# Kernel tuning notes

Measured on AMD Instinct MI355X. Metric: run time of the kernel, lower is better.

Reference implementation:

```python
import math
import jax, jax.numpy as jnp
from jax import lax


D_MODEL = 1024
BATCH = 16
SEQ = 2048
DEPTH = 2
DEC_BATCH = 8
DEC_SEQ = 8192

D_PLE = 256
RW_HEADS = 8
RW_HEAD_DIM = 64
RW_WIDTH = RW_HEADS * RW_HEAD_DIM
W_LORA = 64
A_LORA = 64
RW_CONV_COLS = 3 * RW_WIDTH + 2 * W_LORA + A_LORA
DA_HEADS = 4
DA_QK_DIM = 64
DA_V_DIM = 2 * DA_QK_DIM
DA_WIDTH = DA_HEADS * DA_V_DIM
MIX_WIDTH = RW_WIDTH + DA_WIDTH
IN_COLS = RW_CONV_COLS + RW_WIDTH + 4 * DA_WIDTH
CONV_WIDTH = 3
Q_BLOCK = 128
NORM_EPS = 1e-6
LN_X_EPS = 64e-5
KK_EPS = 1e-12
ALIBI_MAX_BIAS = 8.0


def rmsnorm(x, g, eps=NORM_EPS):
    xf = x.astype(jnp.float32)
    y = xf * lax.rsqrt(jnp.mean(xf * xf, axis=-1, keepdims=True) + eps)
    return (y * g.astype(jnp.float32)).astype(x.dtype)


def centred_conv(x, w, b):
    pad = CONV_WIDTH // 2
    S = x.shape[1]
    xp = jnp.pad(x, ((0, 0), (pad, pad), (0, 0)))
    out = b
    for i in range(CONV_WIDTH):
        out = out + xp[:, i:i + S] * w[i]
    return out


def both_dirs(t):
    tm = jnp.moveaxis(t, 1, 0)
    return jnp.stack([tm, tm[::-1]], axis=1)


def rwkv7_mixer(c, w0, w_up, a0, a_up, k_k, k_a, r_k, ln_g, ln_b):
    f32 = jnp.float32
    B, S, _ = c.shape
    H, N = RW_HEADS, RW_HEAD_DIM
    o = 3 * RW_WIDTH
    r = c[..., :RW_WIDTH].astype(f32).reshape(B, S, H, N)
    k = c[..., RW_WIDTH:2 * RW_WIDTH].astype(f32).reshape(B, S, H, N)
    v = c[..., 2 * RW_WIDTH:o].astype(f32).reshape(B, S, H, N)
    zw = c[..., o:o + 2 * W_LORA].astype(f32).reshape(B, S, 2, W_LORA)
    za = c[..., o + 2 * W_LORA:].astype(f32)
    w_logit = w0.astype(f32) + jnp.einsum('bsdr,drc->bsdc', jnp.tanh(zw), w_up.astype(f32))
    decay = jnp.exp(-jnp.exp(-jax.nn.softplus(-w_logit) - 0.5)).reshape(B, S, 2, H, N)
    a = jax.nn.sigmoid(a0.astype(f32) + za @ a_up.astype(f32)).reshape(B, S, H, N)
    kk = k * k_k.astype(f32).reshape(H, N)
    kk = kk * lax.rsqrt(jnp.sum(kk * kk, axis=-1, keepdims=True) + KK_EPS)
    k = k * (1.0 + (a - 1.0) * k_a.astype(f32).reshape(H, N))
    dtm = jnp.moveaxis(decay, 1, 0)
    w_s = jnp.stack([dtm[:, :, 0], dtm[::-1, :, 1]], axis=1)
    xs = (both_dirs(r), w_s, both_dirs(k), both_dirs(v), both_dirs(-kk), both_dirs(kk * a))

    def step(state, inp):
        r_t, w_t, k_t, v_t, a_t, b_t = inp
        sa = jnp.einsum('dbhij,dbhj->dbhi', state, a_t)
        state = (state * w_t[..., None, :] + sa[..., :, None] * b_t[..., None, :]
                 + v_t[..., :, None] * k_t[..., None, :])
        y_t = jnp.einsum('dbhij,dbhj->dbhi', state, r_t)
        return state, y_t

    state0 = jnp.zeros((2, B, H, N, N), f32)
    _, ys = lax.scan(step, state0, xs)
    y = jnp.moveaxis(ys[:, 0] + ys[::-1, 1], 0, 1)
    mu = jnp.mean(y, axis=-1, keepdims=True)
    var = jnp.mean(jnp.square(y - mu), axis=-1, keepdims=True)
    y = ((y - mu) * lax.rsqrt(var + LN_X_EPS) * ln_g.astype(f32).reshape(H, N)
         + ln_b.astype(f32).reshape(H, N))
    bonus = jnp.sum(r * k * r_k.astype(f32), axis=-1, keepdims=True) * v
    return (y + bonus).reshape(B, S, RW_WIDTH)


def diff_attention_mixer(q, k, v, q_norm, k_norm, lam_vec, subln, lam_init):
    f32 = jnp.float32
    B, S, _ = q.shape
    H, d, dv = DA_HEADS, DA_QK_DIM, DA_V_DIM
    q = rmsnorm(q.reshape(B, S, H, 2, d), q_norm) * (d ** -0.5)
    k = rmsnorm(k.reshape(B, S, H, 2, d), k_norm)
    v = v.reshape(B, S, H, dv)
    lv = lam_vec.astype(f32)
    lam = jnp.exp(jnp.sum(lv[0] * lv[1])) - jnp.exp(jnp.sum(lv[2] * lv[3])) + lam_init
    slopes = 2.0 ** (-ALIBI_MAX_BIAS * jnp.arange(1, H + 1, dtype=f32) / H)
    nb = S // Q_BLOCK
    q_blocks = jnp.moveaxis(q.reshape(B, nb, Q_BLOCK, H, 2, d), 1, 0)
    starts = jnp.arange(nb, dtype=jnp.int32) * Q_BLOCK
    kpos = jnp.arange(S, dtype=jnp.int32)

    def attend(args):
        qb, q0 = args
        s = jnp.einsum('bqhmd,bkhmd->bhmqk', qb, k, preferred_element_type=f32)
        qpos = q0 + jnp.arange(Q_BLOCK, dtype=jnp.int32)
        dist = jnp.abs(qpos[:, None] - kpos[None, :]).astype(f32)
        s = s - slopes[None, :, None, None, None] * dist
        pr = jax.nn.softmax(s, axis=-1)
        att = pr[:, :, 0] - lam * pr[:, :, 1]
        return jnp.einsum('bhqk,bkhe->bqhe', att.astype(v.dtype), v)

    o = lax.map(attend, (q_blocks, starts))
    o = jnp.moveaxis(o, 0, 1).reshape(B, S, H, dv)
    o = rmsnorm(o, subln) * (1.0 - lam_init)
    return o.reshape(B, S, DA_WIDTH)


def hybrid_layer(h, p_i, lam_init, prm):
    u = rmsnorm(h, prm['norm_pre'])
    proj = u @ prm['w_in']
    o0 = RW_CONV_COLS
    o1 = o0 + RW_WIDTH
    o2 = o1 + DA_WIDTH
    o3 = o2 + DA_WIDTH
    o4 = o3 + DA_WIDTH
    c = centred_conv(proj[..., :o0], prm['rw_conv_w'], prm['rw_conv_b'])
    y_rw = rwkv7_mixer(c, prm['rw_w0'], prm['rw_w_up'], prm['rw_a0'], prm['rw_a_up'],
                       prm['rw_k_k'], prm['rw_k_a'], prm['rw_r_k'], prm['rw_ln_g'], prm['rw_ln_b'])
    y_rw = y_rw.astype(h.dtype) * jax.nn.silu(proj[..., o0:o1])
    y_da = diff_attention_mixer(proj[..., o1:o2], proj[..., o2:o3], proj[..., o3:o4],
                                prm['da_q_norm'], prm['da_k_norm'], prm['da_lambda'],
                                prm['da_subln'], lam_init)
    y_da = y_da.astype(h.dtype) * jax.nn.silu(proj[..., o4:])
    h = h + jnp.concatenate([y_rw, y_da], axis=-1) @ prm['w_out']
    e = rmsnorm(p_i @ prm['ple_proj'], prm['ple_norm'])
    gate = jax.nn.sigmoid(h @ prm['ple_gate_w'] + prm['ple_gate_b'])
    return h + gate * e


def run_trunk(x, p, params):
    h = x
    for i in range(DEPTH):
        prm = {name: arr[i] for name, arr in params.items()}
        lam_init = 0.8 - 0.6 * math.exp(-0.3 * i)
        h = hybrid_layer(h, p[i], lam_init, prm)
    return h


def setup_inputs(seed: int = 0) -> dict:
    key = jax.random.key(seed)
    ks = jax.random.split(key, 32)
    f32 = jnp.float32

    def nrm(k, shape, s):
        return s * jax.random.normal(k, shape, f32)

    return {
        'x_prompt': nrm(ks[0], (BATCH, SEQ, D_MODEL), 1.0),
        'x_sample': nrm(ks[1], (DEC_BATCH, DEC_SEQ, D_MODEL), 1.0),
        'p_prompt': nrm(ks[2], (DEPTH, BATCH, SEQ, D_PLE), 1.0),
        'p_sample': nrm(ks[3], (DEPTH, DEC_BATCH, DEC_SEQ, D_PLE), 1.0),
        'norm_pre': 1.0 + nrm(ks[4], (DEPTH, D_MODEL), 0.05),
        'w_in': nrm(ks[5], (DEPTH, D_MODEL, IN_COLS), D_MODEL ** -0.5),
        'w_out': nrm(ks[6], (DEPTH, MIX_WIDTH, D_MODEL), MIX_WIDTH ** -0.5),
        'rw_conv_w': jnp.array([0.25, 1.0, 0.25], f32)[None, :, None]
                     + nrm(ks[7], (DEPTH, CONV_WIDTH, RW_CONV_COLS), 0.05),
        'rw_conv_b': nrm(ks[8], (DEPTH, RW_CONV_COLS), 0.01),
        'rw_w0': nrm(ks[9], (DEPTH, 2, RW_WIDTH), 1.0) - 0.5,
        'rw_w_up': nrm(ks[10], (DEPTH, 2, W_LORA, RW_WIDTH), 0.5 * W_LORA ** -0.5),
        'rw_a0': nrm(ks[11], (DEPTH, RW_WIDTH), 0.1),
        'rw_a_up': nrm(ks[12], (DEPTH, A_LORA, RW_WIDTH), 0.5 * A_LORA ** -0.5),
        'rw_k_k': 0.85 + nrm(ks[13], (DEPTH, RW_WIDTH), 0.05),
        'rw_k_a': 1.0 + nrm(ks[14], (DEPTH, RW_WIDTH), 0.05),
        'rw_r_k': nrm(ks[15], (DEPTH, RW_HEADS, RW_HEAD_DIM), 0.1),
        'rw_ln_g': 1.0 + nrm(ks[16], (DEPTH, RW_WIDTH), 0.05),
        'rw_ln_b': nrm(ks[17], (DEPTH, RW_WIDTH), 0.01),
        'da_q_norm': 1.0 + nrm(ks[18], (DEPTH, 2, DA_QK_DIM), 0.05),
        'da_k_norm': 1.0 + nrm(ks[19], (DEPTH, 2, DA_QK_DIM), 0.05),
        'da_lambda': nrm(ks[20], (DEPTH, 4, DA_QK_DIM), 0.1),
        'da_subln': 1.0 + nrm(ks[21], (DEPTH, DA_V_DIM), 0.05),
        'ple_proj': nrm(ks[22], (DEPTH, D_PLE, D_MODEL), D_PLE ** -0.5),
        'ple_norm': 1.0 + nrm(ks[23], (DEPTH, D_MODEL), 0.05),
        'ple_gate_w': nrm(ks[24], (DEPTH, D_MODEL, D_MODEL), D_MODEL ** -0.5),
        'ple_gate_b': nrm(ks[25], (DEPTH, D_MODEL), 0.01),
    }


def reference(x_prompt, x_sample, p_prompt, p_sample, norm_pre, w_in, w_out,
              rw_conv_w, rw_conv_b, rw_w0, rw_w_up, rw_a0, rw_a_up, rw_k_k, rw_k_a, rw_r_k,
              rw_ln_g, rw_ln_b, da_q_norm, da_k_norm, da_lambda, da_subln,
              ple_proj, ple_norm, ple_gate_w, ple_gate_b):
    params = dict(norm_pre=norm_pre, w_in=w_in, w_out=w_out,
                  rw_conv_w=rw_conv_w, rw_conv_b=rw_conv_b, rw_w0=rw_w0, rw_w_up=rw_w_up,
                  rw_a0=rw_a0, rw_a_up=rw_a_up, rw_k_k=rw_k_k, rw_k_a=rw_k_a, rw_r_k=rw_r_k,
                  rw_ln_g=rw_ln_g, rw_ln_b=rw_ln_b, da_q_norm=da_q_norm, da_k_norm=da_k_norm,
                  da_lambda=da_lambda, da_subln=da_subln, ple_proj=ple_proj, ple_norm=ple_norm,
                  ple_gate_w=ple_gate_w, ple_gate_b=ple_gate_b)
    y_prompt = run_trunk(x_prompt, p_prompt, params)
    y_sample = run_trunk(x_sample, p_sample, params)
    return (y_prompt, y_sample)
```

## Files before the change

### kernel.hip

```cpp
#include <hip/hip_runtime.h>
#include <hip/hip_cooperative_groups.h>
#include <cstdio>
namespace cg = cooperative_groups;

#define DI __device__ __forceinline__
typedef __attribute__((ext_vector_type(8))) short bf16x8;
typedef __attribute__((ext_vector_type(16))) float f32x16;
typedef __attribute__((ext_vector_type(4))) float f32x4;
typedef __attribute__((ext_vector_type(2))) float f32x2;
typedef __attribute__((ext_vector_type(4))) unsigned u32x4;
typedef __attribute__((ext_vector_type(2))) unsigned u32x2;
typedef unsigned short bf16_t;
#define MFMA(a, b, c) __builtin_amdgcn_mfma_f32_32x32x16_bf16((a), (b), (c), 0, 0, 0)

constexpr int DM = 1024;
constexpr int NP = 16 * 2048;
constexpr int NS = 8 * 8192;
constexpr int NTOK = NP + NS;
constexpr int DPLE = 256;
constexpr int IN_COLS = 4288;
constexpr int NIN = 4352;
constexpr int CRW = 1792;
constexpr int GS = NS;
constexpr float LOG2E = 1.4426950408889634f;
// ... 63 lines not shown
    }
    __syncthreads();
    const int nn = tid >> 3, k8 = (tid & 7) * 8;
    u32x4 o;
    o[0] = pack2(lds[(k8 + 0) * 65 + nn], lds[(k8 + 1) * 65 + nn]);
    o[1] = pack2(lds[(k8 + 2) * 65 + nn], lds[(k8 + 3) * 65 + nn]);
    o[2] = pack2(lds[(k8 + 4) * 65 + nn], lds[(k8 + 5) * 65 + nn]);
    o[3] = pack2(lds[(k8 + 6) * 65 + nn], lds[(k8 + 7) * 65 + nn]);
    *(u32x4*)(dst + (size_t)(n0 + nn) * K + k0 + k8) = o;
  }
}

DI void phase_weights(const Params& P, char* lds) {
  float* l = (float*)lds;
  for (int L = 0; L < 2; ++L) {
    transpose_convert(P.w_in + (size_t)L * DM * IN_COLS, DM, IN_COLS, P.WIN + (size_t)L * NIN * DM, NIN, 1, P.norm_pre + L * DM, l);
    transpose_convert(P.w_out + (size_t)L * DM * DM, DM, DM, P.WOUT + (size_t)L * DM * DM, DM, 0, nullptr, l);
    transpose_convert(P.ple_proj + (size_t)L * DPLE * DM, DPLE, DM, P.WPLE + (size_t)L * DM * DPLE, DM, 0, nullptr, l);
    transpose_convert(P.gate_w + (size_t)L * DM * DM, DM, DM, P.WGATE + (size_t)L * DM * DM, DM, 0, nullptr, l);
    for (int d = 0; d < 2; ++d)
      transpose_convert(P.w_up + (size_t)(L * 2 + d) * 64 * 512, 64, 512, P.WUPT + (size_t)(L * 2 + d) * 512 * 64, 512, 0, nullptr, l);
    transpose_convert(P.a_up + (size_t)L * 64 * 512, 64, 512, P.AUPT + (size_t)L * 512 * 64, 512, 0, nullptr, l);
  }
  if (blockIdx.x == 0 && threadIdx.x < 128) {
    const int L = threadIdx.x >> 6, lane = threadIdx.x & 63;
    const float* lv = P.lam_vec + L * 256;
    float s01 = lv[lane] * lv[64 + lane], s23 = lv[128 + lane] * lv[192 + lane];
    float mq = fmaxf(fabsf(P.q_norm[L * 128 + lane]), fabsf(P.q_norm[L * 128 + 64 + lane]));
    float mk = fmaxf(fabsf(P.k_norm[L * 128 + lane]), fabsf(P.k_norm[L * 128 + 64 + lane]));
    for (int o = 32; o >= 1; o >>= 1) {
      s01 += __shfl_xor(s01, o); s23 += __shfl_xor(s23, o);
      mq = fmaxf(mq, __shfl_xor(mq, o)); mk = fmaxf(mk, __shfl_xor(mk, o));
    }
    if (lane == 0) {
      const float lam_init = 0.8f - 0.6f * expf(-0.3f * (float)L);
      P.consts[L * 4 + 0] = expf(s01) - expf(s23) + lam_init;
      P.consts[L * 4 + 1] = 8.25f * mq * mk * LOG2E;
      P.consts[L * 4 + 2] = lam_init;
    }
  }
}

DI void phase_prep(const Params& P, int L) {
  const float* h0 = L == 0 ? P.x_prompt : P.out;
  const float* h1 = L == 0 ? P.x_sample : P.out + (size_t)NP * DM;
  const float* p0 = P.p_prompt + (size_t)L * NP * DPLE;
  const float* p1 = P.p_sample + (size_t)L * NS * DPLE;
  const int tidp = opq(threadIdx.x);
  const int lane = tidp & 63;
  const int gw = blockIdx.x * (NTHREADS / 64) + (tidp >> 6), nw = gridDim.x * (NTHREADS / 64);
  for (int tok = gw; tok < NTOK; tok += nw) {
    const float* hr = tok < NP ? h0 + (size_t)tok * DM : h1 + (size_t)(tok - NP) * DM;
    float ss = 0.f;
#pragma unroll
    for (int i = 0; i < 4; ++i) {
      f32x4 v = *(const f32x4*)(hr + i * 256 + lane * 4);
      ss += v[0] * v[0] + v[1] * v[1] + v[2] * v[2] + v[3] * v[3];
      u32x2 o = {pack2(v[0], v[1]), pack2(v[2], v[3])};
      *(u32x2*)(P.X + (size_t)tok * DM + i * 256 + lane * 4) = o;
    }
    for (int o = 32; o >= 1; o >>= 1) ss += __shfl_xor(ss, o);
    if (lane == 0) P.RS[tok] = rsqrtf(ss * (1.f / DM) + 1e-6f);
    const float* pr = tok < NP ? p0 + (size_t)tok * DPLE : p1 + (size_t)(tok - NP) * DPLE;
    f32x4 v = *(const f32x4*)(pr + lane * 4);
    u32x2 o = {pack2(v[0], v[1]), pack2(v[2], v[3])};
    *(u32x2*)(P.PB + (size_t)tok * DPLE + lane * 4) = o;
  }
}

constexpr int GSTR = 144;
constexpr int GA_BYTES = 256 * GSTR;
constexpr int GSTAGE = 2 * GA_BYTES;

DI void gemm_mainloop(const bf16_t* __restrict__ A, int lda, const bf16_t* __restrict__ Bw, int ldb, int K,
                      int m0, int n0, char* lds, f32x16 (&acc)[2][4]) {
  const int tid = opq(threadIdx.x), lane = tid & 63, w = tid >> 6, hh = lane >> 5, r = lane & 31;
  const int wm = w >> 1, wn = w & 1;
#pragma unroll
  for (int mi = 0; mi < 2; ++mi)
#pragma unroll
    for (int ni = 0; ni < 4; ++ni)
#pragma unroll
      for (int i = 0; i < 16; ++i) acc[mi][ni][i] = 0.f;
  const int lrow = tid >> 3, lkc = tid & 7;
  const bf16_t* ap = A + (size_t)(m0 + lrow) * lda + lkc * 8;
  const bf16_t* bp = Bw + (size_t)(n0 + lrow) * ldb + lkc * 8;
  const int nk = K >> 6;
  u32x4 ra[4], rb[4];
#pragma unroll
  for (int i = 0; i < 4; ++i) {
    ra[i] = *(const u32x4*)(ap + (size_t)(64 * i) * lda);
    rb[i] = *(const u32x4*)(bp + (size_t)(64 * i) * ldb);
  }
  __syncthreads();
#pragma unroll
  for (int i = 0; i < 4; ++i) {
    *(u32x4*)(lds + (lrow + 64 * i) * GSTR + lkc * 16) = ra[i];
    *(u32x4*)(lds + GA_BYTES + (lrow + 64 * i) * GSTR + lkc * 16) = rb[i];
  }
  __syncthreads();
  for (int kt = 0; kt < nk; ++kt) {
    const bool more = kt + 1 < nk;
    if (more) {
#pragma unroll
      for (int i = 0; i < 4; ++i) {
        ra[i] = *(const u32x4*)(ap + (size_t)(64 * i) * lda + (kt + 1) * 64);
        rb[i] = *(const u32x4*)(bp + (size_t)(64 * i) * ldb + (kt + 1) * 64);
      }
    }
    __builtin_amdgcn_sched_barrier(0);
    const char* sa = lds + (kt & 1) * GSTAGE + (wm * 64 + r) * GSTR + hh * 16;
    const char* sb = lds + (kt & 1) * GSTAGE + GA_BYTES + (wn * 128 + r) * GSTR + hh * 16;
    bf16x8 fa[2][2], fb[2][4];
#pragma unroll
    for (int mi = 0; mi < 2; ++mi) fa[0][mi] = *(const bf16x8*)(sa + mi * 32 * GSTR);
#pragma unroll
    for (int ni = 0; ni < 4; ++ni) fb[0][ni] = *(const bf16x8*)(sb + ni * 32 * GSTR);
#pragma unroll
    for (int ks = 0; ks < 4; ++ks) {
      if (ks < 3) {
#pragma unroll
        for (int mi = 0; mi < 2; ++mi) fa[(ks + 1) & 1][mi] = *(const bf16x8*)(sa + mi * 32 * GSTR + (ks + 1) * 32);
#pragma unroll
        for (int ni = 0; ni < 4; ++ni) fb[(ks + 1) & 1][ni] = *(const bf16x8*)(sb + ni * 32 * GSTR + (ks + 1) * 32);
      }
      __builtin_amdgcn_sched_barrier(0);
#pragma unroll
      for (int mi = 0; mi < 2; ++mi)
#pragma unroll
        for (int ni = 0; ni < 4; ++ni) acc[mi][ni] = MFMA(fb[ks & 1][ni], fa[ks & 1][mi], acc[mi][ni]);
      __builtin_amdgcn_sched_barrier(0);
    }
    if (more) {
      char* d = lds + ((kt + 1) & 1) * GSTAGE;
#pragma unroll
      for (int i = 0; i < 4; ++i) {
        *(u32x4*)(d + (lrow + 64 * i) * GSTR + lkc * 16) = ra[i];
        *(u32x4*)(d + GA_BYTES + (lrow + 64 * i) * GSTR + lkc * 16) = rb[i];
      }
    }
    __syncthreads();
  }
}

DI bool xcd_tile(int rd, int nM, int nN, int& mt, int& nt) {
  const int xcd = blockIdx.x & 7, j = blockIdx.x >> 3;
  const int u = (rd * 8 + xcd) * 32 + j;
  if (u >= nM * nN) return false;
  const int band = u / (8 * nN), rem = u % (8 * nN);
  nt = rem >> 3; mt = band * 8 + (rem & 7);
  return true;
}

DI void phase_inproj(const Params& P, int L, const Group& G, char* lds) {
  const int tid = opq(threadIdx.x), lane = tid & 63, w = tid >> 6, hh = lane >> 5, r = lane & 31;
  const int wm = w >> 1, wn = w & 1;
  const int nmt = G.ntok >> 8, ntile = nmt * 17;
  const bf16_t* A = P.X + (size_t)G.tok0 * DM;
  const bf16_t* Bw = P.WIN + (size_t)L * NIN * DM;
  for (int rd = 0; rd * 256 < ntile; ++rd) {
    int mt, nt;
    if (!xcd_tile(rd, nmt, 17, mt, nt)) continue;
    const int m0 = mt << 8, n0 = nt << 8;
    f32x16 acc[2][4];
    gemm_mainloop(A, DM, Bw, DM, DM, m0, n0, lds, acc);
    const int colw = n0 + wn * 128 + 4 * hh;
    if (nt < 7) {
#pragma unroll
      for (int mi = 0; mi < 2; ++mi) {
        const int row = m0 + wm * 64 + mi * 32 + r;
        const float rsv = P.RS[G.tok0 + row];
        bf16_t* dst = P.CR + (size_t)row * CRW + colw;
#pragma unroll
        for (int ni = 0; ni < 4; ++ni)
#pragma unroll
          for (int q4 = 0; q4 < 4; ++q4) {
            u32x2 o = {pack2(acc[mi][ni][4 * q4] * rsv, acc[mi][ni][4 * q4 + 1] * rsv),
                       pack2(acc[mi][ni][4 * q4 + 2] * rsv, acc[mi][ni][4 * q4 + 3] * rsv)};
            *(u32x2*)(dst + ni * 32 + q4 * 8) = o;
          }
      }
    } else if (nt < 9 || nt >= 15) {
      bf16_t* dbase = nt < 9 ? P.GRW : P.GDA;
      const int c0 = colw - (nt < 9 ? 1792 : 3840);
#pragma unroll
      for (int mi = 0; mi < 2; ++mi) {
        const int row = m0 + wm * 64 + mi * 32 + r;
        const float rsv = P.RS[G.tok0 + row];
        bf16_t* dst = dbase + (size_t)row * 512 + c0;
#pragma unroll
        for (int ni = 0; ni < 4; ++ni)
#pragma unroll
          for (int q4 = 0; q4 < 4; ++q4) {
            u32x2 o = {pack2(siluf_(acc[mi][ni][4 * q4] * rsv), siluf_(acc[mi][ni][4 * q4 + 1] * rsv)),
                       pack2(siluf_(acc[mi][ni][4 * q4 + 2] * rsv), siluf_(acc[mi][ni][4 * q4 + 3] * rsv))};
            *(u32x2*)(dst + ni * 32 + q4 * 8) = o;
          }
      }
    } else if (nt < 13) {
      const bool isq = nt < 11;
      bf16_t* dbase = isq ? P.Q : P.KB;
      const int c0 = colw - (isq ? 2304 : 2816);
      const float* g = (isq ? P.q_norm : P.k_norm) + L * 128 + 4 * hh;
      const float osc = isq ? 0.125f * LOG2E : 1.f;
#pragma unroll
      for (int mi = 0; mi < 2; ++mi) {
        const int row = m0 + wm * 64 + mi * 32 + r;
        const float rsv = P.RS[G.tok0 + row];
        bf16_t* dst = dbase + (size_t)row * 512 + c0;
#pragma unroll
        for (int gi = 0; gi < 2; ++gi) {
          float ss = 0.f;
#pragma unroll
          for (int t2 = 0; t2 < 2; ++t2)
#pragma unroll
            for (int i = 0; i < 16; ++i) { const float v = acc[mi][2 * gi + t2][i] * rsv; ss += v * v; }
          ss += __shfl_xor(ss, 32);
          const float sc = rsqrtf(ss * (1.f / 64.f) + 1e-6f) * rsv * osc;
#pragma unroll
          for (int t2 = 0; t2 < 2; ++t2)
#pragma unroll
            for (int q4 = 0; q4 < 4; ++q4) {
              const f32x4 gv = *(const f32x4*)(g + gi * 64 + t2 * 32 + q4 * 8);
              u32x2 o = {pack2(acc[mi][2 * gi + t2][4 * q4] * sc * gv[0], acc[mi][2 * gi + t2][4 * q4 + 1] * sc * gv[1]),
                         pack2(acc[mi][2 * gi + t2][4 * q4 + 2] * sc * gv[2], acc[mi][2 * gi + t2][4 * q4 + 3] * sc * gv[3])};
              *(u32x2*)(dst + (2 * gi + t2) * 32 + q4 * 8) = o;
            }
        }
      }
    } else {
      const int hd = (n0 + wn * 128 - 3328) >> 7;
      const int row0 = m0 + wm * 64;
      const int b = row0 / G.S, s0 = row0 % G.S;
#pragma unroll
      for (int mi = 0; mi < 2; ++mi) {
        const int s = s0 + mi * 32 + r;
        const float rsv = P.RS[G.tok0 + b * G.S + s];
        bf16_t* dst = P.VT + ((size_t)((b * 4 + hd) * 128 + 4 * hh)) * G.S + s;
        const size_t Sz = (size_t)G.S;
#pragma unroll
        for (int ni = 0; ni < 4; ++ni)
#pragma unroll
          for (int q4 = 0; q4 < 4; ++q4) {
            bf16_t* pq = dst + (size_t)(ni * 32 + 8 * q4) * Sz;
            pq[0] = f2bf(acc[mi][ni][4 * q4] * rsv);
            pq[Sz] = f2bf(acc[mi][ni][4 * q4 + 1] * rsv);
            pq[2 * Sz] = f2bf(acc[mi][ni][4 * q4 + 2] * rsv);
            pq[3 * Sz] = f2bf(acc[mi][ni][4 * q4 + 3] * rsv);
            __builtin_amdgcn_sched_barrier(0);
          }
      }
    }
  }
}

DI void phase_outproj(const Params& P, int L, char* lds) {
  const int tid = opq(threadIdx.x), lane = tid & 63, w = tid >> 6, hh = lane >> 5, r = lane & 31;
  const int wm = w >> 1, wn = w & 1;
  const float* h0 = L == 0 ? P.x_prompt : P.out;
  const float* h1 = L == 0 ? P.x_sample : P.out + (size_t)NP * DM;
  const int nmt = NTOK >> 8, ntile = nmt * 4;
  for (int rd2 = 0; rd2 * 256 < 2 * ntile; ++rd2) {
    const bool isE = rd2 * 256 >= ntile;
    int mt, nt;
    if (!xcd_tile(isE ? rd2 - ntile / 256 : rd2, nmt, 4, mt, nt)) continue;
    const int m0 = mt << 8, n0 = nt << 8;
    const int colw = n0 + wn * 128 + 4 * hh;
    f32x16 acc[2][4];
    if (!isE) {
      gemm_mainloop(P.X, DM, P.WOUT + (size_t)L * DM * DM, DM, DM, m0, n0, lds, acc);
#pragma unroll
      for (int mi = 0; mi < 2; ++mi) {
        const int row = m0 + wm * 64 + mi * 32 + r;
        const float* hr = (row < NP ? h0 + (size_t)row * DM : h1 + (size_t)(row - NP) * DM) + colw;
        float* op = P.out + (size_t)row * DM + colw;
        bf16_t* rp = P.R1 + (size_t)row * DM + colw;
#pragma unroll
        for (int ni = 0; ni < 4; ++ni)
#pragma unroll
          for (int q4 = 0; q4 < 4; ++q4) {
            f32x4 hv = *(const f32x4*)(hr + ni * 32 + q4 * 8);
            hv[0] += acc[mi][ni][4 * q4]; hv[1] += acc[mi][ni][4 * q4 + 1];
            hv[2] += acc[mi][ni][4 * q4 + 2]; hv[3] += acc[mi][ni][4 * q4 + 3];
            *(f32x4*)(op + ni * 32 + q4 * 8) = hv;
            u32x2 o = {pack2(hv[0], hv[1]), pack2(hv[2], hv[3])};
            *(u32x2*)(rp + ni * 32 + q4 * 8) = o;
          }
      }
    } else {
      gemm_mainloop(P.PB, DPLE, P.WPLE + (size_t)L * DM * DPLE, DPLE, DPLE, m0, n0, lds, acc);
#pragma unroll
      for (int mi = 0; mi < 2; ++mi) {
        const int row = m0 + wm * 64 + mi * 32 + r;
        bf16_t* rp = P.R2 + (size_t)row * DM + colw;
        float ss = 0.f;
#pragma unroll
        for (int ni = 0; ni < 4; ++ni)
#pragma unroll
          for (int q4 = 0; q4 < 4; ++q4) {
            const float v0 = acc[mi][ni][4 * q4], v1 = acc[mi][ni][4 * q4 + 1], v2 = acc[mi][ni][4 * q4 + 2], v3 = acc[mi][ni][4 * q4 + 3];
            ss += v0 * v0 + v1 * v1 + v2 * v2 + v3 * v3;
            u32x2 o = {pack2(v0, v1), pack2(v2, v3)};
            *(u32x2*)(rp + ni * 32 + q4 * 8) = o;
          }
        ss += __shfl_xor(ss, 32);
        if (hh == 0) P.EPART[(size_t)(nt * 2 + wn) * NTOK + row] = ss;
      }
    }
  }
}

DI void phase_gate(const Params& P, int L, char* lds) {
  const int tid = opq(threadIdx.x), lane = tid & 63, w = tid >> 6, hh = lane >> 5, r = lane & 31;
  const int wm = w >> 1, wn = w & 1;
  const int nmt = NTOK >> 8, ntile = nmt * 4;
  for (int rd = 0; rd * 256 < ntile; ++rd) {
    int mt, nt;
    if (!xcd_tile(rd, nmt, 4, mt, nt)) continue;
    const int m0 = mt << 8, n0 = nt << 8;
    const int colw = n0 + wn * 128 + 4 * hh;
    f32x16 acc[2][4];
    gemm_mainloop(P.R1, DM, P.WGATE + (size_t)L * DM * DM, DM, DM, m0, n0, lds, acc);
    const float* gbp = P.gate_b + L * DM + colw;
    const float* pnp = P.ple_norm + L * DM + colw;
#pragma unroll
    for (int mi = 0; mi < 2; ++mi) {
      const int row = m0 + wm * 64 + mi * 32 + r;
      float es = 0.f;
#pragma unroll
      for (int j = 0; j < 8; ++j) es += P.EPART[(size_t)j * NTOK + row];
      const float rse = rsqrtf(es * (1.f / DM) + 1e-6f);
      float* op = P.out + (size_t)row * DM + colw;
      const bf16_t* ep = P.R2 + (size_t)row * DM + colw;
#pragma unroll
      for (int ni = 0; ni < 4; ++ni)
#pragma unroll
        for (int q4 = 0; q4 < 4; ++q4) {
          const int co = ni * 32 + q4 * 8;
          const f32x4 gb = *(const f32x4*)(gbp + co), pn = *(const f32x4*)(pnp + co);
          const u32x2 ev = *(const u32x2*)(ep + co);
          f32x4 hv = *(const f32x4*)(op + co);
          hv[0] += sigmoidf_(acc[mi][ni][4 * q4] + gb[0]) * (bflo(ev[0]) * rse * pn[0]);
          hv[1] += sigmoidf_(acc[mi][ni][4 * q4 + 1] + gb[1]) * (bfhi(ev[0]) * rse * pn[1]);
          hv[2] += sigmoidf_(acc[mi][ni][4 * q4 + 2] + gb[2]) * (bflo(ev[1]) * rse * pn[2]);
          hv[3] += sigmoidf_(acc[mi][ni][4 * q4 + 3] + gb[3]) * (bfhi(ev[1]) * rse * pn[3]);
          *(f32x4*)(op + co) = hv;
        }
    }
  }
}

constexpr int TC = 32;
constexpr int CB_OP = TC * 64 * 4;
constexpr int CB_BYTES = 6 * CB_OP + 128 + 1024;
constexpr int PW_BYTES = 10 * 640 + 2 * 8 * 144;
constexpr int PW_BASE = 2 * CB_BYTES;

template <int N> DI void red64v(float (&x)[N]) {
#pragma unroll
  for (int i = 0; i < N; ++i) x[i] += dppf<0xB1>(x[i]);
#pragma unroll
  for (int i = 0; i < N; ++i) x[i] += dppf<0x4E>(x[i]);
#pragma unroll
  for (int i = 0; i < N; ++i) x[i] += dppf<0x141>(x[i]);
#pragma unroll
  for (int i = 0; i < N; ++i) x[i] += dppf<0x140>(x[i]);
#pragma unroll
  for (int i = 0; i < N; ++i) x[i] += __shfl_xor(x[i], 16);
#pragma unroll
  for (int i = 0; i < N; ++i) x[i] += __shfl_xor(x[i], 32);
}

struct ScanOps { f32x4 a0, a1, b0, b1, k0, k1, r0, r1; f32x2 v; };

DI ScanOps scan_load(const float* __restrict__ ob, int s, int coff, int row0) {
  ScanOps o;
  const float* p = ob + s * 64 + coff;
  o.a0 = *(const f32x4*)(p + TC * 64);       o.a1 = *(const f32x4*)(p + TC * 64 + 4);
  o.b0 = *(const f32x4*)(p + 2 * TC * 64);   o.b1 = *(const f32x4*)(p + 2 * TC * 64 + 4);
  o.k0 = *(const f32x4*)(p + 3 * TC * 64);   o.k1 = *(const f32x4*)(p + 3 * TC * 64 + 4);
  o.r0 = *(const f32x4*)(p + 4 * TC * 64);   o.r1 = *(const f32x4*)(p + 4 * TC * 64 + 4);
  o.v = *(const f32x2*)(ob + 5 * TC * 64 + s * 64 + row0);
  return o;
}

DI f32x2 lo2(f32x4 x) { return f32x2{x[0], x[1]}; }
DI f32x2 hi2(f32x4 x) { return f32x2{x[2], x[3]}; }

DI f32x2 scan_step(f32x2 (&st)[2][4], const ScanOps& o) {
  const f32x2 a[4] = {lo2(o.a0), hi2(o.a0), lo2(o.a1), hi2(o.a1)};
  const f32x2 bv[4] = {lo2(o.b0), hi2(o.b0), lo2(o.b1), hi2(o.b1)};
  const f32x2 kv[4] = {lo2(o.k0), hi2(o.k0), lo2(o.k1), hi2(o.k1)};
  const f32x2 rv[4] = {lo2(o.r0), hi2(o.r0), lo2(o.r1), hi2(o.r1)};
  f32x2 y;
#pragma unroll
  for (int rr = 0; rr < 2; ++rr) {
    f32x2 p = st[rr][0] * a[0];
    p = st[rr][1] * a[1] + p; p = st[rr][2] * a[2] + p; p = st[rr][3] * a[3] + p;
    const float sa = red8(p[0] + p[1]);
    const f32x2 sa2 = {sa, sa};
    const f32x2 v2 = {o.v[rr], o.v[rr]};
    f32x2 q = {0.f, 0.f};
#pragma unroll
    for (int j = 0; j < 4; ++j) {
      f32x2 x = sa2 * bv[j] + st[rr][j];
      x = v2 * kv[j] + x;
      st[rr][j] = x;
      q = x * rv[j] + q;
    }
    y[rr] = red8(q[0] + q[1]);
  }
  return y;
}

DI void scan_task(const Params& P, int L_, const Group& G, int task, char* lds) {
  const int L = opqs(__builtin_amdgcn_readfirstlane(L_));
  const int tid = opq(threadIdx.x), lane = tid & 63, w = tid >> 6;
  const int dir = task & 1, b = task >> 4, hd = (task >> 1) & 7;
  const int S = G.S, nc = S / TC;
  const int sg = dir ? -1 : 1;
  const bf16_t* crb = P.CR + (size_t)b * S * CRW;

  const int srow0 = (w & 3) * 16 + (lane >> 3) * 2, scs = lane & 7;
  f32x2 st[2][4];
#pragma unroll
  for (int rr = 0; rr < 2; ++rr)
#pragma unroll
    for (int j = 0; j < 4; ++j) st[rr][j] = f32x2{0.f, 0.f};

  const int pw = w & 3, ec = lane, hh = lane >> 5, r = lane & 31;
  char* pwb = lds + PW_BASE + pw * PW_BYTES;
  const int ch = hd * 64 + ec;
  const float c_kk = P.k_k[L * 512 + ch], c_ka = P.k_a[L * 512 + ch], c_rk = P.r_k[L * 512 + ch];
  const float* cw = P.conv_w + (size_t)L * 3 * 1728;
  const float* cb = P.conv_b + (size_t)L * 1728;
  const bf16_t* wsrcW = P.WUPT + (size_t)(L * 2 + dir) * 512 * 64 + (size_t)(hd * 64 + r) * 64 + hh * 8;
  const bf16_t* wsrcA = P.AUPT + (size_t)L * 512 * 64 + (size_t)(hd * 64 + r) * 64 + hh * 8;
  const float* w0p = P.w0 + (size_t)(L * 2 + dir) * 512 + hd * 64 + r;
  const float* a0p = P.a0 + (size_t)L * 512 + hd * 64 + r;

  auto prepare = [&](int cc, char* cbuf) {
    float* oW = (float*)cbuf; float* oA = (float*)(cbuf + CB_OP); float* oB = (float*)(cbuf + 2 * CB_OP);
    float* oK = (float*)(cbuf + 3 * CB_OP); float* oR = (float*)(cbuf + 4 * CB_OP); float* oV = (float*)(cbuf + 5 * CB_OP);
    float* oBon = (float*)(cbuf + 6 * CB_OP);
    const int ln = opq(lane);
    const int tbase = dir ? S - cc * TC - 8 * pw - 9 : cc * TC + 8 * pw - 1;
    {
      u32x4 rv[7];
#pragma unroll
      for (int it = 0; it < 7; ++it) {
        int id = ln + it * 64;
        id = id < 400 ? id : 399;
        const int rr = id / 40, cc8 = id % 40, q = cc8 >> 3, c8 = (cc8 & 7) * 8;
        const int tok = tbase + rr;
        const bool ok = tok >= 0 && tok < S;
        const int tokc = tok < 0 ? 0 : (tok >= S ? S - 1 : tok);
        const int col = (q == 0 ? hd * 64 : q == 1 ? 512 + hd * 64 : q == 2 ? 1024 + hd * 64 : q == 3 ? 1536 + dir * 64 : 1664) + c8;
        const u32x4 v = *(const u32x4*)(crb + (size_t)tokc * CRW + col);
        const u32x4 z = {0u, 0u, 0u, 0u};
        rv[it] = ok ? v : z;
      }
#pragma unroll
      for (int it = 0; it < 7; ++it) {
        int id = ln + it * 64;
        id = id < 400 ? id : 399;
        *(u32x4*)(pwb + (id / 40) * 640 + (id % 40) * 16) = rv[it];
      }
    }
    asm volatile("" ::: "memory");
    float cwp[5], cwc[5], cwn[5], cbb[5];
#pragma unroll
    for (int q = 0; q < 5; ++q) {
      const int cqq = (q == 0 ? hd * 64 : q == 1 ? 512 + hd * 64 : q == 2 ? 1024 + hd * 64 : q == 3 ? 1536 + dir * 64 : 1664) + ln;
      const float w0 = cw[cqq], w1 = cw[1728 + cqq], w2 = cw[2 * 1728 + cqq];
      cwp[q] = dir ? w2 : w0; cwc[q] = w1; cwn[q] = dir ? w0 : w2; cbb[q] = cb[cqq];
    }
    bf16x8 lf[2][2][4];
#pragma unroll
    for (int nb = 0; nb < 2; ++nb)
#pragma unroll
      for (int ks = 0; ks < 4; ++ks) {
        lf[0][nb][ks] = *(const bf16x8*)(wsrcW + nb * 32 * 64 + ks * 16);
        lf[1][nb][ks] = *(const bf16x8*)(wsrcA + nb * 32 * 64 + ks * 16);
      }
    const bf16_t* raw = (const bf16_t*)pwb;
    bf16_t* zt = (bf16_t*)(pwb + 6400); bf16_t* za = (bf16_t*)(pwb + 6400 + 8 * 144);
    float kreg[8];
#pragma unroll
    for (int hf = 0; hf < 2; ++hf) {
      float xr[6][5];
#pragma unroll
      for (int j = 0; j < 6; ++j) {
        const int vi = hf * 4 + j - 1;
        const int jj = dir ? 8 - vi : vi + 1;
#pragma unroll
        for (int q = 0; q < 5; ++q) xr[j][q] = bf2f(raw[jj * 320 + q * 64 + ln]);
      }
#pragma unroll
      for (int i = 0; i < 4; ++i) {
        float v[5];
#pragma unroll
        for (int q = 0; q < 5; ++q) v[q] = cbb[q] + cwp[q] * xr[i][q] + cwc[q] * xr[i + 1][q] + cwn[q] * xr[i + 2][q];
// ... 417 lines not shown
```

Measured before the change: 12.01 ms.

## Replace dense GEMM phases with a persistent pipelined 16x16 MFMA GEMM engine

```diff
diff --git a/kernel.hip b/kernel.hip
--- a/kernel.hip
+++ b/kernel.hip
@@ -239,15 +239,286 @@
   return true;
 }
 
+namespace pg8 {
+#define PG8_LAS __attribute__((address_space(3)))
+constexpr int BM = 256, BK = 64, HALF = 128, HTB = HALF * BK * 2  , STAGE_BYTES = 8 * HTB, NXCD = 8, WGM = 8;
+__host__ __device__ __forceinline__ int lds_byte(int r, int c) { const int st = (r >> 4) * 2 + (c >> 5), rr = r & 15, cc = c & 31, ob = rr * 64 + cc * 2; return st * 1024 + (ob ^ (((ob >> 9) & 1) << 5)); }
+__host__ __device__ __forceinline__ void stage_rc(int b, int& R, int& C) { const int st = b / 1024, sb = b % 1024, swz = sb ^ (((sb >> 9) & 1) << 5); R = (st >> 1) * 16 + swz / 64; C = (st & 1) * 32 + (swz % 64) / 2; }
+__host__ __device__ __forceinline__ int perm32(int rho) { const int n = rho >> 4, i = rho & 15; return 8 * (i >> 2) + 4 * n + (i & 3); }
+
+struct Unit { int pm, pn; };
+struct Gemm { const bf16_t* A; const bf16_t* Bt; int M, N, K; };
+template <class Epi, class Sched, bool ALIGN_EPI = false, bool SP2 = false>
+__device__ __forceinline__ void gemm_phase(PG8_LAS unsigned char* lds, const Gemm g, const Sched& S, const Epi& E) {
+    const int tid = opq(threadIdx.x), wid = __builtin_amdgcn_readfirstlane(tid >> 6), lane = tid & 63, wr = wid >> 2, wc = wid & 3, fr = lane & 15, fq = lane >> 4;
+    const int K = g.K, nt = K / BK;
+    unsigned voffA[2], voffB[2];
+#pragma unroll
+    for (int i = 0; i < 2; ++i) { int R, C; stage_rc(tid * 16 + i * 8192, R, C); const int Rb = Epi::PERM ? ((R & ~31) + perm32(R & 31)) : R;
+        voffA[i] = (unsigned)(R * K + C) * 2u; voffB[i] = (unsigned)(Rb * K + C) * 2u; }
+    const size_t kstep = (size_t)(BK * 2);
+    const size_t hstep = (size_t)HALF * K * 2;
+    const size_t tstep = 2 * hstep;
+    const unsigned ldsw = (unsigned)wid * 1024u;
+    const int aoff = lds_byte(wr * 64 + fr, fq * 8), boff = lds_byte(wc * 32 + fr, fq * 8);
+#define PG8_SA(b, h) (((b) * 2 + (h)) * HTB)
+#define PG8_SB(b, h) ((4 + (b) * 2 + (h)) * HTB)
+#define PG8_STAGE(bufoff, gbase, voff) do { _Pragma("unroll") for (int _i = 0; _i < 2; ++_i) \
+        __builtin_amdgcn_global_load_lds((const unsigned*)((const char*)(gbase) + (voff)[_i]), (PG8_LAS unsigned*)(lds + (bufoff) + ldsw + _i * 8192), 16, 0, 0); } while (0)
+#define PG8_LDA(dst, b, h) do { _Pragma("unroll") for (int m = 0; m < 4; ++m) _Pragma("unroll") for (int k = 0; k < 2; ++k) dst[m][k] = *(const PG8_LAS bf16x8*)(lds + PG8_SA(b, h) + aoff + m * 2048 + k * 1024); } while (0)
+#define PG8_LDB(dst, b, h) do { _Pragma("unroll") for (int n = 0; n < 2; ++n) _Pragma("unroll") for (int k = 0; k < 2; ++k) dst[n][k] = *(const PG8_LAS bf16x8*)(lds + PG8_SB(b, h) + boff + n * 2048 + k * 1024); } while (0)
+#define PG8_MMA(ai, bj, At, Bt) do { __builtin_amdgcn_s_setprio(1); _Pragma("unroll") for (int m = 0; m < 4; ++m) _Pragma("unroll") for (int n = 0; n < 2; ++n) _Pragma("unroll") for (int k = 0; k < 2; ++k) \
+        acc[ai][bj][m][n] = __builtin_amdgcn_mfma_f32_16x16x32_bf16(Bt[n][k], At[m][k], acc[ai][bj][m][n], 0, 0, 0); __builtin_amdgcn_s_setprio(0); } while (0)
+#define PG8_WAIT_V(n) asm volatile("s_waitcnt vmcnt(" #n ")" ::: "memory")
+#define PG8_WAIT_L(n) asm volatile("s_waitcnt lgkmcnt(" #n ")" ::: "memory")
+#define PG8_BAR __builtin_amdgcn_s_barrier()
+#define PG8_SCHED __builtin_amdgcn_sched_barrier(0)
+    Unit cur, nxt; int ui = 0;
+    if (!S.next(0, cur)) return;
+    f32x4 acc[2][2][4][2];
+#pragma unroll
+    for (int a = 0; a < 2; ++a)
+#pragma unroll
+        for (int b = 0; b < 2; ++b)
+#pragma unroll
+            for (int m = 0; m < 4; ++m)
+#pragma unroll
+                for (int n = 0; n < 2; ++n) acc[a][b][m][n] = (f32x4){0.f, 0.f, 0.f, 0.f};
+    bf16x8 At[4][2], B0[2][2], B1[2][2];
+    const char* cA = (const char*)g.A + (size_t)cur.pm * tstep; const char* cB = (const char*)g.Bt + (size_t)cur.pn * tstep;
+    S.a_ready(cur);
+    if constexpr (SP2) {
+        PG8_STAGE(PG8_SB(0, 0), cB, voffB); PG8_STAGE(PG8_SB(0, 1), cB + hstep, voffB); PG8_STAGE(PG8_SA(0, 0), cA, voffA); PG8_STAGE(PG8_SA(0, 1), cA + hstep, voffA);
+        if (wr == 1) PG8_BAR;
+        PG8_WAIT_V(2); PG8_BAR;
+        PG8_STAGE(PG8_SB(1, 0), cB + kstep, voffB); PG8_STAGE(PG8_SA(1, 0), cA + kstep, voffA); PG8_STAGE(PG8_SB(1, 1), cB + hstep + kstep, voffB);
+        PG8_WAIT_V(6); PG8_BAR;
+    } else {
+        PG8_STAGE(PG8_SB(0, 0), cB, voffB); PG8_STAGE(PG8_SA(0, 0), cA, voffA); PG8_STAGE(PG8_SB(0, 1), cB + hstep, voffB); PG8_STAGE(PG8_SA(0, 1), cA + hstep, voffA);
+        if (wr == 1) PG8_BAR;
+        PG8_WAIT_V(4); PG8_BAR;
+        PG8_STAGE(PG8_SB(1, 0), cB + kstep, voffB); PG8_STAGE(PG8_SA(1, 0), cA + kstep, voffA); PG8_STAGE(PG8_SB(1, 1), cB + hstep + kstep, voffB);
+        PG8_WAIT_V(6); PG8_BAR;
+    }
+    for (;;) {
+        const bool has_next = S.next(ui + 1, nxt);
+        const char* nA = has_next ? (const char*)g.A + (size_t)nxt.pm * tstep : cA; const char* nB = has_next ? (const char*)g.Bt + (size_t)nxt.pn * tstep : cB;
+        for (int t = 0; t < nt; t += 2) {
+            const bool last = (t == nt - 2);
+            const char* a1 = cA + (size_t)(t + 1) * kstep;
+            const char* a2 = last ? nA : cA + (size_t)(t + 2) * kstep; const char* b2 = last ? nB : cB + (size_t)(t + 2) * kstep;
+            const char* a3 = a2 + kstep; const char* b3 = b2 + kstep;
+            if (last && has_next) S.a_ready(nxt);
+            if constexpr (SP2) {
+            PG8_LDB(B0, 0, 0); PG8_LDB(B1, 0, 1); PG8_SCHED; PG8_LDA(At, 0, 0); PG8_STAGE(PG8_SA(1, 1), a1 + hstep, voffA);
+            PG8_WAIT_V(8); PG8_WAIT_L(0); PG8_BAR; PG8_MMA(0, 0, At, B0); PG8_MMA(0, 1, At, B1); PG8_BAR; PG8_SCHED;
+            PG8_LDA(At, 0, 1); PG8_STAGE(PG8_SB(0, 0), b2, voffB); PG8_STAGE(PG8_SB(0, 1), b2 + hstep, voffB); PG8_STAGE(PG8_SA(0, 0), a2, voffA);
+            PG8_WAIT_V(8); PG8_WAIT_L(0); PG8_BAR; PG8_MMA(1, 0, At, B0); PG8_MMA(1, 1, At, B1); PG8_BAR; PG8_SCHED;
+            PG8_LDB(B0, 1, 0); PG8_LDB(B1, 1, 1); PG8_SCHED; PG8_LDA(At, 1, 0); PG8_STAGE(PG8_SA(0, 1), a2 + hstep, voffA);
+            PG8_WAIT_V(8); PG8_WAIT_L(0); PG8_BAR; PG8_MMA(0, 0, At, B0); PG8_MMA(0, 1, At, B1); PG8_BAR; PG8_SCHED;
+            PG8_LDA(At, 1, 1); PG8_STAGE(PG8_SB(1, 0), b3, voffB); PG8_STAGE(PG8_SB(1, 1), b3 + hstep, voffB); PG8_STAGE(PG8_SA(1, 0), a3, voffA);
+            PG8_WAIT_V(8); PG8_WAIT_L(0); PG8_BAR; PG8_MMA(1, 0, At, B0); PG8_MMA(1, 1, At, B1); PG8_BAR; PG8_SCHED;
+            } else {
+            PG8_LDB(B0, 0, 0); PG8_SCHED; PG8_LDA(At, 0, 0); PG8_STAGE(PG8_SA(1, 1), a1 + hstep, voffA);
+            PG8_WAIT_L(8); PG8_BAR; PG8_WAIT_L(0); PG8_MMA(0, 0, At, B0); PG8_BAR; PG8_SCHED;
+            PG8_LDB(B1, 0, 1); PG8_STAGE(PG8_SB(0, 0), b2, voffB);
+            PG8_BAR; PG8_WAIT_L(0); PG8_MMA(0, 1, At, B1); PG8_BAR;
+            PG8_LDA(At, 0, 1); PG8_STAGE(PG8_SA(0, 0), a2, voffA);
+            PG8_BAR; PG8_WAIT_L(0); PG8_MMA(1, 0, At, B0); PG8_BAR; PG8_SCHED;
+            PG8_STAGE(PG8_SB(0, 1), b2 + hstep, voffB);
+            PG8_WAIT_V(6); PG8_BAR; PG8_MMA(1, 1, At, B1); PG8_BAR;
+            PG8_LDB(B0, 1, 0); PG8_SCHED; PG8_LDA(At, 1, 0); PG8_STAGE(PG8_SA(0, 1), a2 + hstep, voffA);
+            PG8_WAIT_L(8); PG8_BAR; PG8_WAIT_L(0); PG8_MMA(0, 0, At, B0); PG8_BAR; PG8_SCHED;
+            PG8_LDB(B1, 1, 1); PG8_STAGE(PG8_SB(1, 0), b3, voffB);
+            PG8_BAR; PG8_WAIT_L(0); PG8_MMA(0, 1, At, B1); PG8_BAR;
+            PG8_LDA(At, 1, 1); PG8_STAGE(PG8_SA(1, 0), a3, voffA);
+            PG8_BAR; PG8_WAIT_L(0); PG8_MMA(1, 0, At, B0); PG8_BAR; PG8_SCHED;
+            PG8_STAGE(PG8_SB(1, 1), b3 + hstep, voffB);
+            PG8_WAIT_V(6); PG8_BAR; PG8_MMA(1, 1, At, B1); PG8_BAR;
+            }
+        }
+        if constexpr (ALIGN_EPI) { if (wr == 0) PG8_BAR; }
+        if constexpr (!Epi::AFTER_DRAIN) { E(acc, cur, wr, wc, fr, fq); S.done(cur); }
+        if (!has_next) break;
+#pragma unroll
+        for (int a = 0; a < 2; ++a)
+#pragma unroll
+            for (int b = 0; b < 2; ++b)
+#pragma unroll
+                for (int m = 0; m < 4; ++m)
+#pragma unroll
+                    for (int n = 0; n < 2; ++n) acc[a][b][m][n] = (f32x4){0.f, 0.f, 0.f, 0.f};
+        cur = nxt; cA = nA; cB = nB; ++ui;
+        if constexpr (ALIGN_EPI) { if (wr == 1) PG8_BAR; }
+    }
+    PG8_WAIT_V(0);
+    if constexpr (!ALIGN_EPI) { if (wr == 0) PG8_BAR; }
+    PG8_BAR;
+    if constexpr (Epi::AFTER_DRAIN) { E.fused(acc, cur, wr, wc, fr, fq, lds, wid, lane); S.done(cur); }
+#undef PG8_SA
+#undef PG8_SB
+#undef PG8_STAGE
+#undef PG8_LDA
+#undef PG8_LDB
+#undef PG8_MMA
+#undef PG8_WAIT_V
+#undef PG8_WAIT_L
+#undef PG8_BAR
+#undef PG8_SCHED
+}
+}
+
+struct TileSched {
+  int nM, nN, skip_lo, skip_hi;
+  DI bool next(int i, pg8::Unit& u) const {
+    const int nNe = nN - (skip_hi - skip_lo);
+    const int t = blockIdx.x + i * gridDim.x;
+    if (t >= nM * nNe) return false;
+    int pn = t % nNe; const int pm = t / nNe;
+    if (pn >= skip_lo) pn += skip_hi - skip_lo;
+    u.pm = pm; u.pn = pn; return true;
+  }
+  DI void a_ready(const pg8::Unit&) const {}
+  DI void done(const pg8::Unit&) const {}
+};
+
+DI u32x4 pack8(f32x4 a, f32x4 b) { u32x4 w = {pack2(a[0], a[1]), pack2(a[2], a[3]), pack2(b[0], b[1]), pack2(b[2], b[3])}; return w; }
+
+struct InProjEpi {
+  static constexpr bool PERM = true, AFTER_DRAIN = false;
+  const float* RS; bf16_t* CR; bf16_t* GRW; bf16_t* GDA; bf16_t* VT; int tok0, S;
+  DI void operator()(const f32x4 (&acc)[2][2][4][2], const pg8::Unit& u, int wr, int wc, int fr, int fq) const {
+    const int row0 = u.pm * 256 + wr * 64 + fr, col0 = u.pn * 256 + wc * 32 + 8 * fq;
+#pragma unroll
+    for (int ai = 0; ai < 2; ++ai)
+#pragma unroll
+      for (int m = 0; m < 4; ++m) {
+        const int row = row0 + ai * 128 + m * 16;
+        const float rsv = RS[tok0 + row];
+#pragma unroll
+        for (int bj = 0; bj < 2; ++bj) {
+          const int col = col0 + bj * 128;
+          const f32x4 v0 = acc[ai][bj][m][0] * rsv, v1 = acc[ai][bj][m][1] * rsv;
+          if (u.pn < 7) {
+            *(u32x4*)(CR + (size_t)row * CRW + col) = pack8(v0, v1);
+          } else if (u.pn < 9 || u.pn >= 15) {
+            bf16_t* dst = (u.pn < 9 ? GRW + (col - 1792) : GDA + (col - 3840)) + (size_t)row * 512;
+            const f32x4 s0 = {siluf_(v0[0]), siluf_(v0[1]), siluf_(v0[2]), siluf_(v0[3])};
+            const f32x4 s1 = {siluf_(v1[0]), siluf_(v1[1]), siluf_(v1[2]), siluf_(v1[3])};
+            *(u32x4*)dst = pack8(s0, s1);
+          } else {
+            const int cv = col - 3328, hd = cv >> 7, dv = cv & 127;
+            const int b = row / S, s = row % S;
+            bf16_t* dst = VT + ((size_t)((b * 4 + hd) * 128 + dv)) * S + s;
+            const size_t Sz = (size_t)S;
+            dst[0] = f2bf(v0[0]); dst[Sz] = f2bf(v0[1]); dst[2 * Sz] = f2bf(v0[2]); dst[3 * Sz] = f2bf(v0[3]);
+            dst[4 * Sz] = f2bf(v1[0]); dst[5 * Sz] = f2bf(v1[1]); dst[6 * Sz] = f2bf(v1[2]); dst[7 * Sz] = f2bf(v1[3]);
+          }
+        }
+        __builtin_amdgcn_sched_barrier(0);
+      }
+  }
+};
+
+struct OutProjEpi {
+  static constexpr bool PERM = true, AFTER_DRAIN = false;
+  const float* h0; const float* h1; float* out; bf16_t* R1;
+  DI void operator()(const f32x4 (&acc)[2][2][4][2], const pg8::Unit& u, int wr, int wc, int fr, int fq) const {
+    const int row0 = u.pm * 256 + wr * 64 + fr, col0 = u.pn * 256 + wc * 32 + 8 * fq;
+#pragma unroll
+    for (int ai = 0; ai < 2; ++ai)
+#pragma unroll
+      for (int m = 0; m < 4; ++m) {
+        const int row = row0 + ai * 128 + m * 16;
+        const float* hr = (row < NP ? h0 + (size_t)row * DM : h1 + (size_t)(row - NP) * DM);
+#pragma unroll
+        for (int bj = 0; bj < 2; ++bj) {
+          const int col = col0 + bj * 128;
+          const f32x4 a0 = *(const f32x4*)(hr + col) + acc[ai][bj][m][0];
+          const f32x4 a1 = *(const f32x4*)(hr + col + 4) + acc[ai][bj][m][1];
+          *(f32x4*)(out + (size_t)row * DM + col) = a0;
+          *(f32x4*)(out + (size_t)row * DM + col + 4) = a1;
+          *(u32x4*)(R1 + (size_t)row * DM + col) = pack8(a0, a1);
+        }
+        __builtin_amdgcn_sched_barrier(0);
+      }
+  }
+};
+
+struct EEpi {
+  static constexpr bool PERM = true, AFTER_DRAIN = false;
+  bf16_t* R2; float* EPART;
+  DI void operator()(const f32x4 (&acc)[2][2][4][2], const pg8::Unit& u, int wr, int wc, int fr, int fq) const {
+    const int row0 = u.pm * 256 + wr * 64 + fr, col0 = u.pn * 256 + wc * 32 + 8 * fq;
+#pragma unroll
+    for (int ai = 0; ai < 2; ++ai)
+#pragma unroll
+      for (int m = 0; m < 4; ++m) {
+        const int row = row0 + ai * 128 + m * 16;
+        float ss = 0.f;
+#pragma unroll
+        for (int bj = 0; bj < 2; ++bj) {
+          const f32x4 v0 = acc[ai][bj][m][0], v1 = acc[ai][bj][m][1];
+          ss += v0[0] * v0[0] + v0[1] * v0[1] + v0[2] * v0[2] + v0[3] * v0[3] + v1[0] * v1[0] + v1[1] * v1[1] + v1[2] * v1[2] + v1[3] * v1[3];
+          *(u32x4*)(R2 + (size_t)row * DM + col0 + bj * 128) = pack8(v0, v1);
+        }
+        ss += __shfl_xor(ss, 16); ss += __shfl_xor(ss, 32);
+        if (fq == 0) EPART[(size_t)(u.pn * 4 + wc) * NTOK + row] = ss;
+        __builtin_amdgcn_sched_barrier(0);
+      }
+  }
+};
+
+struct GateEpi {
+  static constexpr bool PERM = true, AFTER_DRAIN = false;
+  float* out; const bf16_t* R2; const float* EPART; const float* gate_b; const float* ple_norm;
+  DI void operator()(const f32x4 (&acc)[2][2][4][2], const pg8::Unit& u, int wr, int wc, int fr, int fq) const {
+    const int row0 = u.pm * 256 + wr * 64 + fr, col0 = u.pn * 256 + wc * 32 + 8 * fq;
+#pragma unroll
+    for (int ai = 0; ai < 2; ++ai)
+#pragma unroll
+      for (int m = 0; m < 4; ++m) {
+        const int row = row0 + ai * 128 + m * 16;
+        float es = 0.f;
+#pragma unroll
+        for (int j = 0; j < 8; ++j) es += EPART[(size_t)j * NTOK + row];
+        const float rse = rsqrtf(es * (1.f / DM) + 1e-6f);
+#pragma unroll
+        for (int bj = 0; bj < 2; ++bj) {
+          const int col = col0 + bj * 128;
+          const u32x4 ev = *(const u32x4*)(R2 + (size_t)row * DM + col);
+          float* op = out + (size_t)row * DM + col;
+#pragma unroll
+          for (int n = 0; n < 2; ++n) {
+            const f32x4 gb = *(const f32x4*)(gate_b + col + 4 * n), pn = *(const f32x4*)(ple_norm + col + 4 * n);
+            f32x4 hv = *(const f32x4*)(op + 4 * n);
+            const f32x4 a = acc[ai][bj][m][n];
+            hv[0] += sigmoidf_(a[0] + gb[0]) * (bflo(ev[2 * n]) * rse * pn[0]);
+            hv[1] += sigmoidf_(a[1] + gb[1]) * (bfhi(ev[2 * n]) * rse * pn[1]);
+            hv[2] += sigmoidf_(a[2] + gb[2]) * (bflo(ev[2 * n + 1]) * rse * pn[2]);
+            hv[3] += sigmoidf_(a[3] + gb[3]) * (bfhi(ev[2 * n + 1]) * rse * pn[3]);
+            *(f32x4*)(op + 4 * n) = hv;
+          }
+        }
+        __builtin_amdgcn_sched_barrier(0);
+      }
+  }
+};
+
 DI void phase_inproj(const Params& P, int L, const Group& G, char* lds) {
   const int tid = opq(threadIdx.x), lane = tid & 63, w = tid >> 6, hh = lane >> 5, r = lane & 31;
   const int wm = w >> 1, wn = w & 1;
   const int nmt = G.ntok >> 8, ntile = nmt * 17;
   const bf16_t* A = P.X + (size_t)G.tok0 * DM;
   const bf16_t* Bw = P.WIN + (size_t)L * NIN * DM;
-  for (int rd = 0; rd * 256 < ntile; ++rd) {
-    int mt, nt;
-    if (!xcd_tile(rd, nmt, 17, mt, nt)) continue;
+  {
+    const pg8::Gemm g = {A, Bw, G.ntok, NIN, DM};
+    const TileSched sch = {nmt, 17, 9, 13};
+    const InProjEpi epi = {P.RS, P.CR, P.GRW, P.GDA, P.VT, G.tok0, G.S};
+    pg8::gemm_phase<InProjEpi, TileSched, true, true>((PG8_LAS unsigned char*)lds, g, sch, epi);
+  }
+  for (int t = blockIdx.x; t < nmt * 4; t += gridDim.x) {
+    const int mt = t >> 2, nt = 9 + (t & 3);
     const int m0 = mt << 8, n0 = nt << 8;
     f32x16 acc[2][4];
     gemm_mainloop(A, DM, Bw, DM, DM, m0, n0, lds, acc);
@@ -342,39 +613,23 @@
 }
 
 DI void phase_outproj(const Params& P, int L, char* lds) {
-  const int tid = opq(threadIdx.x), lane = tid & 63, w = tid >> 6, hh = lane >> 5, r = lane & 31;
-  const int wm = w >> 1, wn = w & 1;
   const float* h0 = L == 0 ? P.x_prompt : P.out;
   const float* h1 = L == 0 ? P.x_sample : P.out + (size_t)NP * DM;
-  const int nmt = NTOK >> 8, ntile = nmt * 4;
-  for (int rd2 = 0; rd2 * 256 < 2 * ntile; ++rd2) {
-    const bool isE = rd2 * 256 >= ntile;
-    int mt, nt;
-    if (!xcd_tile(isE ? rd2 - ntile / 256 : rd2, nmt, 4, mt, nt)) continue;
-    const int m0 = mt << 8, n0 = nt << 8;
-    const int colw = n0 + wn * 128 + 4 * hh;
-    f32x16 acc[2][4];
-    if (!isE) {
-      gemm_mainloop(P.X, DM, P.WOUT + (size_t)L * DM * DM, DM, DM, m0, n0, lds, acc);
-#pragma unroll
-      for (int mi = 0; mi < 2; ++mi) {
-        const int row = m0 + wm * 64 + mi * 32 + r;
-        const float* hr = (row < NP ? h0 + (size_t)row * DM : h1 + (size_t)(row - NP) * DM) + colw;
-        float* op = P.out + (size_t)row * DM + colw;
-        bf16_t* rp = P.R1 + (size_t)row * DM + colw;
-#pragma unroll
-        for (int ni = 0; ni < 4; ++ni)
-#pragma unroll
-          for (int q4 = 0; q4 < 4; ++q4) {
-            f32x4 hv = *(const f32x4*)(hr + ni * 32 + q4 * 8);
-            hv[0] += acc[mi][ni][4 * q4]; hv[1] += acc[mi][ni][4 * q4 + 1];
-            hv[2] += acc[mi][ni][4 * q4 + 2]; hv[3] += acc[mi][ni][4 * q4 + 3];
-            *(f32x4*)(op + ni * 32 + q4 * 8) = hv;
-            u32x2 o = {pack2(hv[0], hv[1]), pack2(hv[2], hv[3])};
-            *(u32x2*)(rp + ni * 32 + q4 * 8) = o;
-          }
-      }
-    } else {
+  {
+    const pg8::Gemm g = {P.X, P.WOUT + (size_t)L * DM * DM, NTOK, DM, DM};
+    const TileSched sch = {NTOK >> 8, 4, 0, 0};
+    const OutProjEpi epi = {h0, h1, P.out, P.R1};
+    pg8::gemm_phase<OutProjEpi, TileSched, true, true>((PG8_LAS unsigned char*)lds, g, sch, epi);
+  }
+  {
+    const int tid = opq(threadIdx.x), lane = tid & 63, w = tid >> 6, hh = lane >> 5, r = lane & 31;
+    const int wm = w >> 1, wn = w & 1;
+    const int ntile = (NTOK >> 8) * 4;
+    for (int tt = blockIdx.x; tt < ntile; tt += gridDim.x) {
+      const int mt = tt >> 2, nt = tt & 3;
+      const int m0 = mt << 8, n0 = nt << 8;
+      const int colw = n0 + wn * 128 + 4 * hh;
+      f32x16 acc[2][4];
       gemm_mainloop(P.PB, DPLE, P.WPLE + (size_t)L * DM * DPLE, DPLE, DPLE, m0, n0, lds, acc);
 #pragma unroll
       for (int mi = 0; mi < 2; ++mi) {
@@ -398,43 +653,10 @@
 }
 
 DI void phase_gate(const Params& P, int L, char* lds) {
-  const int tid = opq(threadIdx.x), lane = tid & 63, w = tid >> 6, hh = lane >> 5, r = lane & 31;
-  const int wm = w >> 1, wn = w & 1;
-  const int nmt = NTOK >> 8, ntile = nmt * 4;
-  for (int rd = 0; rd * 256 < ntile; ++rd) {
-    int mt, nt;
-    if (!xcd_tile(rd, nmt, 4, mt, nt)) continue;
-    const int m0 = mt << 8, n0 = nt << 8;
-    const int colw = n0 + wn * 128 + 4 * hh;
-    f32x16 acc[2][4];
-    gemm_mainloop(P.R1, DM, P.WGATE + (size_t)L * DM * DM, DM, DM, m0, n0, lds, acc);
-    const float* gbp = P.gate_b + L * DM + colw;
-    const float* pnp = P.ple_norm + L * DM + colw;
-#pragma unroll
-    for (int mi = 0; mi < 2; ++mi) {
-      const int row = m0 + wm * 64 + mi * 32 + r;
-      float es = 0.f;
-#pragma unroll
-      for (int j = 0; j < 8; ++j) es += P.EPART[(size_t)j * NTOK + row];
-      const float rse = rsqrtf(es * (1.f / DM) + 1e-6f);
-      float* op = P.out + (size_t)row * DM + colw;
-      const bf16_t* ep = P.R2 + (size_t)row * DM + colw;
-#pragma unroll
-      for (int ni = 0; ni < 4; ++ni)
-#pragma unroll
-        for (int q4 = 0; q4 < 4; ++q4) {
-          const int co = ni * 32 + q4 * 8;
-          const f32x4 gb = *(const f32x4*)(gbp + co), pn = *(const f32x4*)(pnp + co);
-          const u32x2 ev = *(const u32x2*)(ep + co);
-          f32x4 hv = *(const f32x4*)(op + co);
-          hv[0] += sigmoidf_(acc[mi][ni][4 * q4] + gb[0]) * (bflo(ev[0]) * rse * pn[0]);
-          hv[1] += sigmoidf_(acc[mi][ni][4 * q4 + 1] + gb[1]) * (bfhi(ev[0]) * rse * pn[1]);
-          hv[2] += sigmoidf_(acc[mi][ni][4 * q4 + 2] + gb[2]) * (bflo(ev[1]) * rse * pn[2]);
-          hv[3] += sigmoidf_(acc[mi][ni][4 * q4 + 3] + gb[3]) * (bfhi(ev[1]) * rse * pn[3]);
-          *(f32x4*)(op + co) = hv;
-        }
-    }
-  }
+  const pg8::Gemm g = {P.R1, P.WGATE + (size_t)L * DM * DM, NTOK, DM, DM};
+  const TileSched sch = {NTOK >> 8, 4, 0, 0};
+  const GateEpi epi = {P.out, P.R2, P.EPART, P.gate_b + L * DM, P.ple_norm + L * DM};
+  pg8::gemm_phase<GateEpi, TileSched, true, true>((PG8_LAS unsigned char*)lds, g, sch, epi);
 }
 
 constexpr int TC = 32;
```

Result: faster. 11.29 ms (-6.1%).
